# Optimization experiments

Hardware: AMD Instinct MI355X
Metric: run time of the kernel (lower is better)

Reference implementation:

```python
"""Hybrid decoder layer: parallel short-gated-convolution and multi-head latent attention branches.

Inputs:
  x          (BATCH, SEQ, D_MODEL)  residual stream, float32
  c          (BATCH, D_MODEL)       per-sequence conditioning vector, float32
  positions  (BATCH, SEQ)           int32 token positions (rotary phase)
  per-layer parameters with a leading DEPTH axis.
Output:
  (BATCH, SEQ, D_MODEL) updated residual stream.

Per layer:
  shift, scale, gate = adaLN(c)
  h = RMSNorm_pre(x) * (1 + scale) + shift
  one combined input projection h @ W_in -> columns split into
    [conv v | conv B | conv C | conv z | q latent | kv latent | rope key | mla z | merge gate A | merge gate B]
  branch A: y_A = W_A( silu(z_A) * B * causal_dwconv3( C * v ) )
  branch B: MLA (low-rank q / kv latents, decoupled shared rotary key), causal softmax,
            y_B = W_B( silu(z_B) * concat_heads(attn) )
  m = sigmoid(g_A) * y_A + sigmoid(g_B) * y_B
  x = x + gate * RMSNorm_post( m @ W_out )
"""
import jax, jax.numpy as jnp
from jax import lax
import numpy as np

D_MODEL = 1024
BATCH = 16
SEQ = 2048
DEPTH = 1

CONV_WIDTH = D_MODEL
CONV_K = 3
MLA_HEADS = 8
QK_NOPE = 128
QK_ROPE = 64
V_HEAD = 128
Q_LORA = 384
KV_LORA = 256
MLA_WIDTH = MLA_HEADS * V_HEAD
ROPE_THETA = 10000.0
Q_BLOCK = 128
EPS = 1e-6

_SEGMENTS = [CONV_WIDTH, CONV_WIDTH, CONV_WIDTH, CONV_WIDTH,
             Q_LORA, KV_LORA, QK_ROPE, MLA_WIDTH,
             D_MODEL, D_MODEL]
N_IN = int(sum(_SEGMENTS))
SPLIT_POINTS = [int(v) for v in np.cumsum(_SEGMENTS)[:-1]]


def rms_norm(t, g):
    t32 = t.astype(jnp.float32)
    out = t32 * lax.rsqrt(jnp.mean(t32 * t32, axis=-1, keepdims=True) + EPS) * g.astype(jnp.float32)
    return out.astype(t.dtype)


def rope_tables(positions):
    inv_freq = ROPE_THETA ** (-jnp.arange(0, QK_ROPE, 2, dtype=jnp.float32) / QK_ROPE)
    ang = positions.astype(jnp.float32)[..., None] * inv_freq
    return jnp.cos(ang), jnp.sin(ang)


def apply_rope(t, cos, sin):
    half = t.shape[-1] // 2
    t1, t2 = t[..., :half], t[..., half:]
    cos = cos.astype(t.dtype)
    sin = sin.astype(t.dtype)
    return jnp.concatenate([t1 * cos - t2 * sin, t1 * sin + t2 * cos], axis=-1)


def causal_depthwise_conv(u, w):
    k = w.shape[0]
    s = u.shape[1]
    up = jnp.pad(u, ((0, 0), (k - 1, 0), (0, 0)))
    out = up[:, 0:s] * w[0]
    for j in range(1, k):
        out = out + up[:, j:j + s] * w[j]
    return out


def short_conv_branch(a_v, a_b, a_c, a_z, conv_w, w_conv_out):
    y = a_b * causal_depthwise_conv(a_c * a_v, conv_w)
    y = y * jax.nn.silu(a_z)
    return y @ w_conv_out


def causal_mla_attention(q_nope, q_pe, k_nope, k_pe, v):
    s_len = q_nope.shape[1]
    scale = (QK_NOPE + QK_ROPE) ** -0.5
    outs = []
    for i in range(s_len // Q_BLOCK):
        q0, q1 = i * Q_BLOCK, (i + 1) * Q_BLOCK
        sc = (jnp.einsum('bqhd,bkhd->bhqk', q_nope[:, q0:q1], k_nope[:, :q1])
              + jnp.einsum('bqhr,bkr->bhqk', q_pe[:, q0:q1], k_pe[:, :q1]))
        sc = sc.astype(jnp.float32) * scale
        qpos = jnp.arange(q0, q1)[:, None]
        kpos = jnp.arange(q1)[None, :]
        sc = jnp.where(kpos <= qpos, sc, -jnp.inf)
        p = jax.nn.softmax(sc, axis=-1).astype(v.dtype)
        outs.append(jnp.einsum('bhqk,bkhd->bqhd', p, v[:, :q1]))
    return jnp.concatenate(outs, axis=1)


def mla_branch(q_lat, kv_lat, k_rope, b_z, cos, sin, g_q, w_uq, g_kv, w_ukv, w_mla_out):
    bsz, s_len = q_lat.shape[0], q_lat.shape[1]
    q = (rms_norm(q_lat, g_q) @ w_uq).reshape(bsz, s_len, MLA_HEADS, QK_NOPE + QK_ROPE)
    q_nope = q[..., :QK_NOPE]
    q_pe = apply_rope(q[..., QK_NOPE:], cos[:, :, None, :], sin[:, :, None, :])
    kv = (rms_norm(kv_lat, g_kv) @ w_ukv).reshape(bsz, s_len, MLA_HEADS, QK_NOPE + V_HEAD)
    k_nope = kv[..., :QK_NOPE]
    v = kv[..., QK_NOPE:]
    k_pe = apply_rope(k_rope, cos, sin)
    o = causal_mla_attention(q_nope, q_pe, k_nope, k_pe, v).reshape(bsz, s_len, MLA_WIDTH)
    o = o * jax.nn.silu(b_z)
    return o @ w_mla_out


def setup_inputs(seed: int = 0) -> dict:
    key = jax.random.key(seed)
    ks = jax.random.split(key, 20)
    f32 = jnp.float32

    def w(k, shape, fan_in):
        return jax.random.normal(k, shape, f32) * (fan_in ** -0.5)

    def gain(k, shape):
        return 1.0 + 0.01 * jax.random.normal(k, shape, f32)

    x = jax.random.normal(ks[0], (BATCH, SEQ, D_MODEL), f32)
    c = jax.random.normal(ks[1], (BATCH, D_MODEL), f32)
    positions = jnp.broadcast_to(jnp.arange(SEQ, dtype=jnp.int32)[None, :], (BATCH, SEQ))
    return {
        "x": x,
        "c": c,
        "positions": positions,
        "w_ada": w(ks[2], (DEPTH, D_MODEL, 3 * D_MODEL), D_MODEL) * 0.1,
        "b_ada": 0.01 * jax.random.normal(ks[3], (DEPTH, 3 * D_MODEL), f32),
        "g_pre": gain(ks[4], (DEPTH, D_MODEL)),
        "w_in": w(ks[5], (DEPTH, D_MODEL, N_IN), D_MODEL),
        "conv_w": w(ks[6], (DEPTH, CONV_K, CONV_WIDTH), CONV_K),
        "w_conv_out": w(ks[7], (DEPTH, CONV_WIDTH, D_MODEL), CONV_WIDTH),
        "g_q": gain(ks[8], (DEPTH, Q_LORA)),
        "w_uq": w(ks[9], (DEPTH, Q_LORA, MLA_HEADS * (QK_NOPE + QK_ROPE)), Q_LORA),
        "g_kv": gain(ks[10], (DEPTH, KV_LORA)),
        "w_ukv": w(ks[11], (DEPTH, KV_LORA, MLA_HEADS * (QK_NOPE + V_HEAD)), KV_LORA),
        "w_mla_out": w(ks[12], (DEPTH, MLA_WIDTH, D_MODEL), MLA_WIDTH),
        "w_out": w(ks[13], (DEPTH, D_MODEL, D_MODEL), D_MODEL),
        "g_post": gain(ks[14], (DEPTH, D_MODEL)),
    }


def reference(x, c, positions, w_ada, b_ada, g_pre, w_in, conv_w, w_conv_out,
              g_q, w_uq, g_kv, w_ukv, w_mla_out, w_out, g_post):
    cos, sin = rope_tables(positions)
    for l in range(DEPTH):
        mod = c @ w_ada[l] + b_ada[l]
        shift, scale, gate = jnp.split(mod, 3, axis=-1)
        h = rms_norm(x, g_pre[l]) * (1.0 + scale[:, None, :]) + shift[:, None, :]
        proj = h @ w_in[l]
        (a_v, a_b, a_c, a_z, q_lat, kv_lat, k_rope, b_z,
         gate_a, gate_b) = jnp.split(proj, SPLIT_POINTS, axis=-1)
        y_a = short_conv_branch(a_v, a_b, a_c, a_z, conv_w[l], w_conv_out[l])
        y_b = mla_branch(q_lat, kv_lat, k_rope, b_z, cos, sin,
                         g_q[l], w_uq[l], g_kv[l], w_ukv[l], w_mla_out[l])
        m = jax.nn.sigmoid(gate_a) * y_a + jax.nn.sigmoid(gate_b) * y_b
        o = m @ w_out[l]
        x = x + gate[:, None, :] * rms_norm(o, g_post[l])
    return x
```

## Files before the change

kernel.hip:

```cpp
#include <hip/hip_runtime.h>
#include <hip/hip_cooperative_groups.h>
#include <cstdio>
#include <cstdint>
namespace cg = cooperative_groups;
namespace pg8 {
#define PG8_LAS __attribute__((address_space(3)))
typedef unsigned short bf16_t;
typedef short bf16x8 __attribute__((ext_vector_type(8)));
typedef float f32x4 __attribute__((ext_vector_type(4)));
typedef unsigned u32x4 __attribute__((ext_vector_type(4)));
constexpr int BM = 256, BK = 64, HALF = 128, HTB = HALF * BK * 2  , STAGE_BYTES = 8 * HTB, NXCD = 8, WGM = 8;

__host__ __device__ __forceinline__ int lds_byte(int r, int c) { const int st = (r >> 4) * 2 + (c >> 5), rr = r & 15, cc = c & 31, ob = rr * 64 + cc * 2; return st * 1024 + (ob ^ (((ob >> 9) & 1) << 5)); }
__host__ __device__ __forceinline__ void stage_rc(int b, int& R, int& C) { const int st = b / 1024, sb = b % 1024, swz = sb ^ (((sb >> 9) & 1) << 5); R = (st >> 1) * 16 + swz / 64; C = (st & 1) * 32 + (swz % 64) / 2; }
__host__ __device__ __forceinline__ int perm32(int rho) { const int n = rho >> 4, i = rho & 15; return 8 * (i >> 2) + 4 * n + (i & 3); }

struct Unit { int pm, pn; };
struct Gemm { const bf16_t* A; const bf16_t* Bt; int M, N, K; };

struct StaticOrder {
    int nM, nN, nwg, G, c;
    __host__ __device__ void init(int M, int N, int G_, int c_) { nM = M / BM; nN = N / BM; nwg = nM * nN; G = G_; c = c_; }
    __host__ __device__ bool next(int i, Unit& u) const {
        const long L = (long)i * G + c; if (L >= nwg) return false;
// ... 211 lines not shown
                        o1b[0] = a1[0] * c2[0] - b1[0] * c2[1]; o2b[0] = a1[0] * c2[1] + b1[0] * c2[0];
                        o1b[1] = a1[1] * c2[2] - b1[1] * c2[3]; o2b[1] = a1[1] * c2[3] + b1[1] * c2[2];
                        o1b[2] = a1[2] * c3[0] - b1[2] * c3[1]; o2b[2] = a1[2] * c3[1] + b1[2] * c3[0];
                        o1b[3] = a1[3] * c3[2] - b1[3] * c3[3]; o2b[3] = a1[3] * c3[3] + b1[3] * c3[2];
                        bf16_t* base = KPE + (row >> 5) * 2048 + (row & 31) * 8 + (fq & 1) * 256;
                        st16(base + (fq >> 1) * 512, pk8(o1a, o1b)); st16(base + (2 + (fq >> 1)) * 512, pk8(o2a, o2b));
                    }
                } else if (pn < 23) {
                    bf16_t* p = A2 + row * 2048 + 1024 + (pn - 19) * 256 + cb;
                    st16(p, pk8(silu4(a0), silu4(a1))); st16(p + 128, pk8(silu4(b0), silu4(b1)));
                } else {
                    f32x4 r0, r1, s0, s1;
#pragma unroll
                    for (int j = 0; j < 4; ++j) {
                        const float ea0 = 1.0f + __expf(-a0[j]), eb0 = 1.0f + __expf(-b0[j]), ea1 = 1.0f + __expf(-a1[j]), eb1 = 1.0f + __expf(-b1[j]);
                        s0[j] = __builtin_amdgcn_rcpf(eb0); s1[j] = __builtin_amdgcn_rcpf(eb1);
                        r0[j] = eb0 * __builtin_amdgcn_rcpf(ea0); r1[j] = eb1 * __builtin_amdgcn_rcpf(ea1);
                    }
                    st16(R + row * 1024 + (pn - 23) * 128 + cb, pk8(r0, r1)); st16(SB + row * 1024 + (pn - 23) * 128 + cb, pk8(s0, s1));
                }
            }
    }
};

struct EpiConv {
    static constexpr bool PERM = true, AFTER_DRAIN = false, HAS_MID = false; static constexpr int MID_T = 0;
    unsigned char* ws; const float* conv_w;
    __device__ __forceinline__ void mid(AccT&, const Unit&, int, int, int, int) const {}
    __device__ __forceinline__ void operator()(const AccT& acc, const Unit& u, int wr, int wc, int fr_, int fq_) const {
        int fr = fr_, fq = fq_; asm volatile("" : "+v"(fr), "+v"(fq));
        const int c0 = u.pn * 128 + wc * 32 + 8 * fq;
        const bf16_t* const U = (const bf16_t*)(ws + WS_RB); bf16_t* const A2 = (bf16_t*)(ws + WS_A2);
        const f32x4 w0a = *(const f32x4*)(conv_w + c0), w0b = *(const f32x4*)(conv_w + c0 + 4);
        const f32x4 w1a = *(const f32x4*)(conv_w + 1024 + c0), w1b = *(const f32x4*)(conv_w + 1024 + c0 + 4);
        const f32x4 w2a = *(const f32x4*)(conv_w + 2048 + c0), w2b = *(const f32x4*)(conv_w + 2048 + c0 + 4);
#pragma unroll
        for (int ai = 0; ai < 2; ++ai) {
            u32x4 uu[4][3];
#pragma unroll
            for (int m = 0; m < 4; ++m) { const size_t row = (size_t)ROW_OF(ai, m); const int s = (int)(row & 2047); const u32x4 z4 = {0u, 0u, 0u, 0u};
                uu[m][2] = *(const u32x4*)(U + row * 1024 + c0);
                uu[m][1] = s >= 1 ? *(const u32x4*)(U + (row - 1) * 1024 + c0) : z4;
                uu[m][0] = s >= 2 ? *(const u32x4*)(U + (row - 2) * 1024 + c0) : z4; }
#pragma unroll
            for (int m = 0; m < 4; ++m) { const size_t row = (size_t)ROW_OF(ai, m);
                const u32x4 u0 = uu[m][0], u1 = uu[m][1], u2 = uu[m][2];
                const f32x4 ga = acc[ai][0][m][0] * silu4(acc[ai][1][m][0]), gb = acc[ai][0][m][1] * silu4(acc[ai][1][m][1]);
                const f32x4 ca = w0a * (f32x4){bf_lo(u0.x), bf_hi(u0.x), bf_lo(u0.y), bf_hi(u0.y)} + w1a * (f32x4){bf_lo(u1.x), bf_hi(u1.x), bf_lo(u1.y), bf_hi(u1.y)} + w2a * (f32x4){bf_lo(u2.x), bf_hi(u2.x), bf_lo(u2.y), bf_hi(u2.y)};
                const f32x4 cbv = w0b * (f32x4){bf_lo(u0.z), bf_hi(u0.z), bf_lo(u0.w), bf_hi(u0.w)} + w1b * (f32x4){bf_lo(u1.z), bf_hi(u1.z), bf_lo(u1.w), bf_hi(u1.w)} + w2b * (f32x4){bf_lo(u2.z), bf_hi(u2.z), bf_lo(u2.w), bf_hi(u2.w)};
                st16(A2 + row * 2048 + c0, pk8(ga * ca, gb * cbv)); }
            asm volatile("" ::: "memory");
        }
    }
};

struct EpiQUp {
    static constexpr bool PERM = true, AFTER_DRAIN = false, HAS_MID = false; static constexpr int MID_T = 0;
    unsigned char* ws;
    __device__ __forceinline__ void mid(AccT&, const Unit&, int, int, int, int) const {}
    __device__ __forceinline__ void operator()(const AccT& acc, const Unit& u, int wr, int wc, int fr_, int fq_) const {
        int fr = fr_, fq = fq_; asm volatile("" : "+v"(fr), "+v"(fq));
        const int pn = u.pn;
        bf16_t* const QI = (bf16_t*)(ws + WS_QIMG); const float* const ssq_q = (const float*)(ws + WS_SSQ); const float* const rope = (const float*)(ws + WS_ROPE);
        float ssv[2][4];
#pragma unroll
        for (int ai = 0; ai < 2; ++ai)
#pragma unroll
            for (int m = 0; m < 4; ++m) ssv[ai][m] = ssq_q[(size_t)ROW_OF(ai, m)];
#pragma unroll
        for (int aim = 0; aim < 4; ++aim) { const int ai = aim >> 1;
            f32x4 cs[4][4];
            if (pn >= 4) {
#pragma unroll
                for (int m = 2 * (aim & 1); m < 2 * (aim & 1) + 2; ++m) { const f32x4* cp = (const f32x4*)(rope + (size_t)ROW_OF(ai, m) * 64 + 16 * fq);
#pragma unroll
                    for (int j = 0; j < 4; ++j) cs[m][j] = cp[j]; }
            }
#pragma unroll
            for (int m = 2 * (aim & 1); m < 2 * (aim & 1) + 2; ++m) {
                const size_t row = (size_t)ROW_OF(ai, m);
                const float sc = QSCALE * __builtin_amdgcn_rsqf(ssv[ai][m] * (1.0f / QLORA) + EPS);
                const int b = (int)(row >> 11), s = (int)(row & 2047);
                const f32x4 a0 = acc[ai][0][m][0] * sc, a1 = acc[ai][0][m][1] * sc, b0 = acc[ai][1][m][0] * sc, b1 = acc[ai][1][m][1] * sc;
                if (pn < 4) {
                    const int ks = 2 * wc + (fq >> 1), h = fq & 1;
                    bf16_t* p = QI + ((size_t)((b * 8 + 2 * pn) * 64 + (s >> 5))) * 6144 + (ks * 2 + h) * 256 + (s & 31) * 8;
                    st16(p, pk8(a0, a1)); st16(p + (size_t)64 * 6144, pk8(b0, b1));
                } else {
                    const int head = 4 * (pn - 4) + wc;
                    const f32x4 c0 = cs[m][0], c1 = cs[m][1], c2 = cs[m][2], c3 = cs[m][3];
                    f32x4 o1a, o1b, o2a, o2b;
                    o1a[0] = a0[0] * c0[0] - b0[0] * c0[1]; o2a[0] = a0[0] * c0[1] + b0[0] * c0[0];
                    o1a[1] = a0[1] * c0[2] - b0[1] * c0[3]; o2a[1] = a0[1] * c0[3] + b0[1] * c0[2];
                    o1a[2] = a0[2] * c1[0] - b0[2] * c1[1]; o2a[2] = a0[2] * c1[1] + b0[2] * c1[0];
                    o1a[3] = a0[3] * c1[2] - b0[3] * c1[3]; o2a[3] = a0[3] * c1[3] + b0[3] * c1[2];
                    o1b[0] = a1[0] * c2[0] - b1[0] * c2[1]; o2b[0] = a1[0] * c2[1] + b1[0] * c2[0];
                    o1b[1] = a1[1] * c2[2] - b1[1] * c2[3]; o2b[1] = a1[1] * c2[3] + b1[1] * c2[2];
                    o1b[2] = a1[2] * c3[0] - b1[2] * c3[1]; o2b[2] = a1[2] * c3[1] + b1[2] * c3[0];
                    o1b[3] = a1[3] * c3[2] - b1[3] * c3[3]; o2b[3] = a1[3] * c3[3] + b1[3] * c3[2];
                    bf16_t* p = QI + ((size_t)((b * 8 + head) * 64 + (s >> 5))) * 6144 + (fq & 1) * 256 + (s & 31) * 8;
                    st16(p + (8 + (fq >> 1)) * 512, pk8(o1a, o1b)); st16(p + (10 + (fq >> 1)) * 512, pk8(o2a, o2b));
                }
            }
            asm volatile("" ::: "memory");
        }
    }
};

struct EpiKVUp {
    static constexpr bool PERM = true, AFTER_DRAIN = false, HAS_MID = false; static constexpr int MID_T = 0;
    unsigned char* ws;
    __device__ __forceinline__ void mid(AccT&, const Unit&, int, int, int, int) const {}
    __device__ __forceinline__ void operator()(const AccT& acc, const Unit& u, int wr, int wc, int fr_, int fq_) const {
        int fr = fr_, fq = fq_; asm volatile("" : "+v"(fr), "+v"(fq));
        const int pn = u.pn;
        bf16_t* const KN = (bf16_t*)(ws + WS_RA); bf16_t* const VI = (bf16_t*)(ws + WS_VIMG); const float* const ssq_kv = (const float*)(ws + WS_SSQ) + T;
        float ssv[2][4];
#pragma unroll
        for (int ai = 0; ai < 2; ++ai)
#pragma unroll
            for (int m = 0; m < 4; ++m) ssv[ai][m] = ssq_kv[(size_t)ROW_OF(ai, m)];
#pragma unroll
        for (int ai = 0; ai < 2; ++ai)
#pragma unroll
            for (int m = 0; m < 4; ++m) {
                const size_t row = (size_t)ROW_OF(ai, m);
                const float sc = __builtin_amdgcn_rsqf(ssv[ai][m] * (1.0f / KVLORA) + EPS);
                const int b = (int)(row >> 11), s = (int)(row & 2047);
                const f32x4 a0 = acc[ai][0][m][0] * sc, a1 = acc[ai][0][m][1] * sc, b0 = acc[ai][1][m][0] * sc, b1 = acc[ai][1][m][1] * sc;
                if (pn < 4) {
                    const int ks = 2 * wc + (fq >> 1), h = fq & 1;
                    bf16_t* p = KN + ((size_t)((b * 8 + 2 * pn) * 64 + (s >> 5))) * 4096 + (ks * 2 + h) * 256 + (s & 31) * 8;
                    st16(p, pk8(a0, a1)); st16(p + (size_t)64 * 4096, pk8(b0, b1));
                } else {
                    bf16_t* p = VI + ((size_t)((b * 8 + 2 * (pn - 4)) * 256 + (s >> 3))) * 1024 + wc * 256 + (s & 7) * 32 + 8 * fq;
                    st16(p, pk8(a0, a1)); st16(p + (size_t)256 * 1024, pk8(b0, b1));
                }
            }
    }
};

struct EpiMerge {
    static constexpr bool PERM = true, AFTER_DRAIN = false, HAS_MID = true; static constexpr int MID_T = 16;
    unsigned char* ws; float* out;
    __device__ __forceinline__ void mid(AccT& acc, const Unit& u, int wr, int wc, int fr_, int fq_) const {
        int fr = fr_, fq = fq_; asm volatile("" : "+v"(fr), "+v"(fq));
        const bf16_t* const R = (const bf16_t*)out;
        u32x4 w[2][4][2];
#pragma unroll
        for (int ai = 0; ai < 2; ++ai)
#pragma unroll
            for (int m = 0; m < 4; ++m)
#pragma unroll
                for (int bj = 0; bj < 2; ++bj) w[ai][m][bj] = __builtin_nontemporal_load((const u32x4*)(R + (size_t)ROW_OF(ai, m) * 1024 + u.pn * 256 + bj * 128 + wc * 32 + 8 * fq));
#pragma unroll
        for (int ai = 0; ai < 2; ++ai)
#pragma unroll
            for (int m = 0; m < 4; ++m)
#pragma unroll
                for (int bj = 0; bj < 2; ++bj) { const u32x4 v = w[ai][m][bj];
                    acc[ai][bj][m][0] *= (f32x4){bf_lo(v.x), bf_hi(v.x), bf_lo(v.y), bf_hi(v.y)};
                    acc[ai][bj][m][1] *= (f32x4){bf_lo(v.z), bf_hi(v.z), bf_lo(v.w), bf_hi(v.w)}; }
        asm volatile("" ::: "memory");
    }
    __device__ __forceinline__ void operator()(const AccT& acc, const Unit& u, int wr, int wc, int fr_, int fq_) const {
        int fr = fr_, fq = fq_; asm volatile("" : "+v"(fr), "+v"(fq));
        const bf16_t* const SB = (const bf16_t*)out + (size_t)T * 1024; bf16_t* const M = (bf16_t*)(ws + WS_RA);
        u32x4 w[2][4][2];
#pragma unroll
        for (int ai = 0; ai < 2; ++ai)
#pragma unroll
            for (int m = 0; m < 4; ++m)
#pragma unroll
                for (int bj = 0; bj < 2; ++bj) w[ai][m][bj] = __builtin_nontemporal_load((const u32x4*)(SB + (size_t)ROW_OF(ai, m) * 1024 + u.pn * 256 + bj * 128 + wc * 32 + 8 * fq));
#pragma unroll
        for (int ai = 0; ai < 2; ++ai)
#pragma unroll
            for (int m = 0; m < 4; ++m)
#pragma unroll
                for (int bj = 0; bj < 2; ++bj) { const u32x4 v = w[ai][m][bj];
                    const size_t off = (size_t)ROW_OF(ai, m) * 1024 + u.pn * 256 + bj * 128 + wc * 32 + 8 * fq;
                    const f32x4 v0 = acc[ai][bj][m][0] * (f32x4){bf_lo(v.x), bf_hi(v.x), bf_lo(v.y), bf_hi(v.y)};
                    const f32x4 v1 = acc[ai][bj][m][1] * (f32x4){bf_lo(v.z), bf_hi(v.z), bf_lo(v.w), bf_hi(v.w)};
                    st16c(M + off, pk8(v0, v1)); }
    }
};

struct EpiOut {
    static constexpr bool PERM = true, AFTER_DRAIN = false, HAS_MID = false; static constexpr int MID_T = 0;
    unsigned char* ws;
    __device__ __forceinline__ void mid(AccT&, const Unit&, int, int, int, int) const {}
    __device__ __forceinline__ void operator()(const AccT& acc, const Unit& u, int wr, int wc, int fr_, int fq_) const {
        int fr = fr_, fq = fq_; asm volatile("" : "+v"(fr), "+v"(fq));
#pragma unroll
        for (int ai = 0; ai < 2; ++ai)
#pragma unroll
            for (int m = 0; m < 4; ++m) {
                const size_t row = (size_t)ROW_OF(ai, m);
                bf16_t* const O = (bf16_t*)(ws + WS_RB); float* const ssq_o = (float*)(ws + WS_SSQ) + 2 * T;
                float s = 0.f;
#pragma unroll
                for (int bj = 0; bj < 2; ++bj) {
                    const f32x4 v0 = acc[ai][bj][m][0], v1 = acc[ai][bj][m][1];
                    s += sumsq4(v0) + sumsq4(v1);
                    st16c(O + row * 1024 + u.pn * 256 + bj * 128 + wc * 32 + 8 * fq, pk8(v0, v1));
                }
                s += __shfl_xor(s, 16); s += __shfl_xor(s, 32);
                if (fq == 0) atomicAdd(ssq_o + row, s);
            }
    }
};

__device__ __forceinline__ float wave_sum(float v) {
#pragma unroll
    for (int o = 1; o < 64; o <<= 1) v += __shfl_xor(v, o);
    return v;
}
__device__ __forceinline__ void transpose_item(const float* W, int ldw, int k0, int srcn0, bf16_t* WT, int ldk, int dstrow0, int dstk0, const float* ksc, LAS float* scr, int lane) {
    float tv[32];
#pragma unroll
    for (int i = 0; i < 32; ++i) { const int kk = 2 * i + (lane >> 5); tv[i] = 0.f;
        if (srcn0 >= 0) { tv[i] = __builtin_nontemporal_load(W + (size_t)(k0 + kk) * ldw + srcn0 + (lane & 31)); } }
#pragma unroll
    for (int i = 0; i < 32; ++i) { const int kk = 2 * i + (lane >> 5); float v = tv[i]; if (srcn0 >= 0 && ksc) v *= ksc[k0 + kk];
        scr[kk * 33 + (lane & 31)] = v; }
    asm volatile("s_waitcnt lgkmcnt(0)" ::: "memory");
    const int c = lane & 7;
#pragma unroll
    for (int j = 0; j < 4; ++j) { const int n = (lane >> 3) + 8 * j; const LAS float* s = scr + (8 * c) * 33 + n;
        u32x4 o; o.x = pk2(s[0 * 33], s[1 * 33]); o.y = pk2(s[2 * 33], s[3 * 33]); o.z = pk2(s[4 * 33], s[5 * 33]); o.w = pk2(s[6 * 33], s[7 * 33]);
        *(u32x4*)(WT + (size_t)(dstrow0 + n) * ldk + dstk0 + 8 * c) = o; }
    asm volatile("s_waitcnt lgkmcnt(0)" ::: "memory");
}
__device__ __forceinline__ int win_src(int vg) {
    const int tnew = vg >> 3, tile = tnew < 8 ? tnew : (tnew < 23 ? tnew + 8 : tnew - 15), half = (vg >> 2) & 1, wc = vg & 3;
    if (tile < 8) return (half ? 2048 : 0) + 128 * tile + 32 * wc;
    if (tile < 16) return (half ? 3072 : 1024) + 128 * (tile - 8) + 32 * wc;
    if (tile == 16) return 4096 + 32 * (vg & 7);
    if (tile == 17) return half ? 4480 + 32 * wc : 4352 + 32 * wc;
    if (tile == 18) return wc < 2 ? 4608 + 64 * half + 32 * wc : (wc == 2 ? 4736 + 32 * half : -1);
    if (tile < 23) return 4800 + 256 * (tile - 19) + 32 * (vg & 7);
    return (half ? 6848 : 5824) + 128 * (tile - 23) + 32 * wc;
}
__device__ __forceinline__ int wuq_src(int vg) {
    const int tile = vg >> 3;
    if (tile < 4) { const int col = vg * 32; return (col >> 7) * 192 + (col & 127); }
    const int half = (vg >> 2) & 1, wc = vg & 3; return (4 * (tile - 4) + wc) * 192 + 128 + 32 * half;
}
__device__ __forceinline__ int wukv_src(int vg) {
    const int col = vg * 32;
    if (col < 1024) return (col >> 7) * 256 + (col & 127);
    const int c2 = col - 1024; return (c2 >> 7) * 256 + 128 + (c2 & 127);
}

struct Ptrs {
    const float *x, *c, *w_ada, *b_ada, *g_pre, *w_in, *conv_w, *w_conv_out, *g_q, *w_uq, *g_kv, *w_ukv, *w_mla_out, *w_out, *g_post; const int* positions;
    float* out; unsigned char* ws;
};

__device__ __forceinline__ void phase0(const Ptrs& P, LAS unsigned char* lds, int G) {
    const int tid = threadIdx.x, lane = tid & 63, wave = __builtin_amdgcn_readfirstlane(tid >> 6);
    const int gt = blockIdx.x * 512 + tid, NGT = G * 512;
    if (blockIdx.x < 96) { LAS float* cl = (LAS float*)lds; LAS float* red = (LAS float*)(lds + 65536); float* mod = (float*)(P.ws + WS_MOD);
      for (int i = tid; i < 16384; i += 512) cl[i] = P.c[i];
      __syncthreads();
      for (int item = blockIdx.x; item < 96; item += G) {
          const int n0 = item * 32, kh = lane >> 5, col = lane & 31; float acc[16];
#pragma unroll
          for (int b = 0; b < 16; ++b) acc[b] = 0.f;
#pragma unroll 8
          for (int it = 0; it < 64; ++it) { const int k = wave * 128 + 2 * it + kh; const float wv = __builtin_nontemporal_load(P.w_ada + (size_t)k * 3072 + n0 + col);
#pragma unroll
              for (int b = 0; b < 16; ++b) acc[b] += cl[b * 1024 + k] * wv; }
#pragma unroll
          for (int b = 0; b < 16; ++b) { acc[b] += __shfl_xor(acc[b], 32); if (lane < 32) red[(wave * 16 + b) * 32 + col] = acc[b]; }
          __syncthreads();
          { const int b = tid >> 5, c2 = tid & 31; float sm = P.b_ada[n0 + c2];
#pragma unroll
            for (int w = 0; w < 8; ++w) sm += red[(w * 16 + b) * 32 + c2];
            mod[b * 3072 + n0 + c2] = sm; }
          __syncthreads();
      } }
    if (blockIdx.x < 96) {
        asm volatile("s_waitcnt vmcnt(0)" ::: "memory"); __syncthreads();
        if (tid == 0) { __builtin_amdgcn_fence(__ATOMIC_RELEASE, "agent"); asm volatile("s_waitcnt vmcnt(0)" ::: "memory");
            __hip_atomic_fetch_add((unsigned*)(P.ws + WS_BAR) + 3520, 1u, __ATOMIC_RELAXED, __HIP_MEMORY_SCOPE_AGENT); }
    }
    float* ssq = (float*)(P.ws + WS_SSQ);
    for (int i = gt; i < 3 * T; i += NGT) ssq[i] = 0.f;
    { float* rope = (float*)(P.ws + WS_ROPE);
      for (int i = gt; i < T * 32; i += NGT) { const int row = i >> 5, j = i & 31;
          const float inv = exp2f(-(float)j * (13.287712379549449f / 32.0f));
          const float ang = (float)P.positions[row] * inv;
          const double rev = (double)ang * 0.15915494309189535; const float fr = (float)(rev - rint(rev));
          float sn, cs; { const float a = fr * 6.283185307179586f; sn = __sinf(a); cs = __cosf(a); }
          *(f32x2_t*)(rope + (size_t)i * 2) = (f32x2_t){cs, sn}; } }
    __syncthreads();
    { LAS float* scr = (LAS float*)(lds + wave * 16384);
      const int first = G > 128 ? 96 : 0;
      const int gw = ((int)blockIdx.x - first) * 8 + wave, NGW = (G - first) * 8;
      bf16_t* WIN = (bf16_t*)(P.ws + WS_WIN); bf16_t* WM = (bf16_t*)(P.ws + WS_WM); bf16_t* WUQ = (bf16_t*)(P.ws + WS_WUQ); bf16_t* WUKV = (bf16_t*)(P.ws + WS_WUKV); bf16_t* WOUT = (bf16_t*)(P.ws + WS_WOUT);
      constexpr int I_IN = 16 * 248, I_M = 32 * 32, I_UQ = 6 * 48, I_UKV = 4 * 64, I_OUT = 16 * 32, NITEMS = I_IN + I_M + I_UQ + I_UKV + I_OUT;
      if ((int)blockIdx.x >= first)
      for (int it = gw; it < NITEMS; it += NGW) {
          int r = it;
          if (r < I_IN) { const int kb = r / 248, vg = r % 248; transpose_item(P.w_in, NIN, kb * 64, win_src(vg), WIN, 1024, vg * 32, kb * 64, nullptr, scr, lane); continue; } r -= I_IN;
          if (r < I_M) { const int kb = r >> 5, nb = r & 31; if (kb < 16) transpose_item(P.w_conv_out, 1024, kb * 64, nb * 32, WM, 2048, nb * 32, kb * 64, nullptr, scr, lane);
                         else transpose_item(P.w_mla_out, 1024, (kb - 16) * 64, nb * 32, WM, 2048, nb * 32, kb * 64, nullptr, scr, lane); continue; } r -= I_M;
          if (r < I_UQ) { const int kb = r / 48, vg = r % 48; transpose_item(P.w_uq, 1536, kb * 64, wuq_src(vg), WUQ, QLORA, vg * 32, kb * 64, P.g_q, scr, lane); continue; } r -= I_UQ;
          if (r < I_UKV) { const int kb = r >> 6, vg = r & 63; transpose_item(P.w_ukv, 2048, kb * 64, wukv_src(vg), WUKV, KVLORA, vg * 32, kb * 64, P.g_kv, scr, lane); continue; } r -= I_UKV;
          { const int kb = r >> 5, nb = r & 31; transpose_item(P.w_out, 1024, kb * 64, nb * 32, WOUT, 1024, nb * 32, kb * 64, nullptr, scr, lane); }
      } }
}

__device__ __forceinline__ void phase1(const Ptrs& P, int G) {
    const int tid = threadIdx.x, lane = tid & 63, wave = tid >> 6;
    const int gw = blockIdx.x * 8 + wave, NGW = G * 8;
    const float* mod = (const float*)(P.ws + WS_MOD); bf16_t* H = (bf16_t*)(P.ws + WS_H);
    if (tid == 0) {
        unsigned* cnt = (unsigned*)(P.ws + WS_BAR) + 3520; const unsigned want = G < 96 ? (unsigned)G : 96u; unsigned sp = 0;
        while (__hip_atomic_load(cnt, __ATOMIC_RELAXED, __HIP_MEMORY_SCOPE_AGENT) < want) { __builtin_amdgcn_s_sleep(2); if (++sp > (1u << 22)) break; }
        __builtin_amdgcn_fence(__ATOMIC_ACQUIRE, "agent"); asm volatile("s_waitcnt vmcnt(0)" ::: "memory");
    }
    __syncthreads();
    for (int row0 = gw; row0 < T; row0 += 2 * NGW) {
        f32x4 v[2][4]; float s[2] = {0.f, 0.f};
#pragma unroll
        for (int r = 0; r < 2; ++r) { const int row = row0 + r * NGW; if (row < T) { const f32x4* xr = (const f32x4*)(P.x + (size_t)row * DM) + lane;
#pragma unroll
            for (int j = 0; j < 4; ++j) v[r][j] = __builtin_nontemporal_load(xr + 64 * j); } }
#pragma unroll
        for (int r = 0; r < 2; ++r) { const int row = row0 + r * NGW; if (row < T) {
#pragma unroll
            for (int j = 0; j < 4; ++j) s[r] += sumsq4(v[r][j]);
            const int b = row >> 11;
            const float rstd = __builtin_amdgcn_rsqf(wave_sum(s[r]) * (1.0f / DM) + EPS);
            u32x2* o8 = (u32x2*)(H + (size_t)row * DM) + lane;
#pragma unroll
            for (int j = 0; j < 4; ++j) {
                const int col = 256 * j + 4 * lane;
                const f32x4 g = *(const f32x4*)(P.g_pre + col), sh = *(const f32x4*)(mod + b * 3072 + col), sc = *(const f32x4*)(mod + b * 3072 + 1024 + col);
                const f32x4 h = v[r][j] * rstd * g * (sc + 1.0f) + sh;
                u32x2 w; w.x = pk2(h[0], h[1]); w.y = pk2(h[2], h[3]); o8[64 * j] = w;
            } } }
    }
}

__device__ __forceinline__ void conv_pass(const Ptrs& P, int G) {
    const int gt = blockIdx.x * 512 + threadIdx.x, NGT = G * 512;
    const bf16_t* U = (const bf16_t*)(P.ws + WS_RB); bf16_t* A2 = (bf16_t*)(P.ws + WS_A2);
    for (int i = gt; i < T * 128; i += NGT) {
        const int row = i >> 7, c0 = (i & 127) * 8, s = row & 2047;
        const u32x4 z4 = {0u, 0u, 0u, 0u};
        const u32x4 u2 = *(const u32x4*)(U + (size_t)row * 1024 + c0);
        const u32x4 u1 = s >= 1 ? *(const u32x4*)(U + (size_t)(row - 1) * 1024 + c0) : z4;
        const u32x4 u0 = s >= 2 ? *(const u32x4*)(U + (size_t)(row - 2) * 1024 + c0) : z4;
        const u32x4 gz = *(const u32x4*)(A2 + (size_t)row * 2048 + c0);
        const f32x4 w0a = *(const f32x4*)(P.conv_w + c0), w0b = *(const f32x4*)(P.conv_w + c0 + 4);
        const f32x4 w1a = *(const f32x4*)(P.conv_w + 1024 + c0), w1b = *(const f32x4*)(P.conv_w + 1024 + c0 + 4);
        const f32x4 w2a = *(const f32x4*)(P.conv_w + 2048 + c0), w2b = *(const f32x4*)(P.conv_w + 2048 + c0 + 4);
        f32x4 ya, yb;
#define CV(W, k) (k == 0 ? bf_lo(W.x) : k == 1 ? bf_hi(W.x) : k == 2 ? bf_lo(W.y) : k == 3 ? bf_hi(W.y) : k == 4 ? bf_lo(W.z) : k == 5 ? bf_hi(W.z) : k == 6 ? bf_lo(W.w) : bf_hi(W.w))
#pragma unroll
        for (int k = 0; k < 4; ++k) {
            ya[k] = CV(gz, k) * (w0a[k] * CV(u0, k) + w1a[k] * CV(u1, k) + w2a[k] * CV(u2, k));
            yb[k] = CV(gz, (k + 4)) * (w0b[k] * CV(u0, (k + 4)) + w1b[k] * CV(u1, (k + 4)) + w2b[k] * CV(u2, (k + 4)));
        }
#undef CV
        *(u32x4*)(A2 + (size_t)row * 2048 + c0) = pk8(ya, yb);
    }
}

__device__ __forceinline__ void final_pass(const Ptrs& P, int G) {
    const int gt = blockIdx.x * 512 + threadIdx.x, NGT = G * 512;
    const bf16_t* O = (const bf16_t*)(P.ws + WS_RB); const float* ssq_o = (const float*)(P.ws + WS_SSQ) + 2 * T; const float* mod = (const float*)(P.ws + WS_MOD);
    for (int i0 = gt; i0 < T * 128; i0 += 4 * NGT) {
        u32x4 o[4]; f32x4 xa[4], xb[4]; float sq[4];
#pragma unroll
        for (int j = 0; j < 4; ++j) { const int i = i0 + j * NGT; if (i < T * 128) { const int row = i >> 7, c0 = (i & 127) * 8;
            o[j] = *(const u32x4*)(O + (size_t)row * 1024 + c0); xa[j] = *(const f32x4*)(P.x + (size_t)row * DM + c0); xb[j] = *(const f32x4*)(P.x + (size_t)row * DM + c0 + 4); sq[j] = ssq_o[row]; } }
#pragma unroll
        for (int j = 0; j < 4; ++j) { const int i = i0 + j * NGT; if (i < T * 128) { const int row = i >> 7, c0 = (i & 127) * 8, b = row >> 11;
            const float rstd = __builtin_amdgcn_rsqf(sq[j] * (1.0f / DM) + EPS);
            const f32x4 ga = *(const f32x4*)(mod + b * 3072 + 2048 + c0) * *(const f32x4*)(P.g_post + c0), gb = *(const f32x4*)(mod + b * 3072 + 2048 + c0 + 4) * *(const f32x4*)(P.g_post + c0 + 4);
            const f32x4 oa = {bf_lo(o[j].x), bf_hi(o[j].x), bf_lo(o[j].y), bf_hi(o[j].y)}, ob = {bf_lo(o[j].z), bf_hi(o[j].z), bf_lo(o[j].w), bf_hi(o[j].w)};
            __builtin_nontemporal_store(xa[j] + ga * oa * rstd, (f32x4*)(P.out + (size_t)row * DM + c0));
            __builtin_nontemporal_store(xb[j] + gb * ob * rstd, (f32x4*)(P.out + (size_t)row * DM + c0 + 4)); } }
    }
}

constexpr int ATT_STAGE = 40960;
__device__ __forceinline__ bf16x8 lds_rd16(LAS const unsigned char* p) { return *(LAS const bf16x8*)p; }
__device__ __forceinline__ float max3f_(float a, float b, float c) { float r; asm("v_max3_f32 %0, %1, %2, %3" : "=v"(r) : "v"(a), "v"(b), "v"(c)); return r; }
__device__ __forceinline__ v4i16_t lds_tr(LAS const unsigned char* p) { return __builtin_amdgcn_ds_read_tr16_b64_v4i16((LAS v4i16_t*)p); }

__device__ __forceinline__ void attn_phase(const Ptrs& P, LAS unsigned char* lds, int vcu) {
    const int tid = threadIdx.x, lane = tid & 63, wid = __builtin_amdgcn_readfirstlane(tid >> 6), r32 = lane & 31, hi = lane >> 5;
    const bf16_t* QI = (const bf16_t*)(P.ws + WS_QIMG); const bf16_t* KN = (const bf16_t*)(P.ws + WS_RA); const bf16_t* KPE = (const bf16_t*)(P.ws + WS_KPE); const bf16_t* VI = (const bf16_t*)(P.ws + WS_VIMG);
    bf16_t* A2 = (bf16_t*)(P.ws + WS_A2);
    const int bh = vcu >> 1, b = bh >> 3, head = bh & 7;
    const bf16_t* kn_b = KN + (size_t)bh * 64 * 4096 + lane * 8; const bf16_t* kpe_b = KPE + (size_t)b * 64 * 2048 + lane * 8; const bf16_t* v_b = VI + (size_t)bh * 256 * 1024 + lane * 8;
    LAS unsigned char* const wz = lds + 2 * ATT_STAGE + wid * 8192;
    const int vb = 24576 + (4 * hi + ((lane & 15) >> 2)) * 64 + ((lane >> 4) & 1) * 32 + (lane & 3) * 8;
#define ISSUE_TILE(t, st) do { _Pragma("unroll") for (int i_ = 0; i_ < 5; ++i_) { const int c_ = wid * 5 + i_; \
        const bf16_t* g_ = c_ < 16 ? kn_b + (size_t)(t) * 8192 + c_ * 512 : (c_ < 24 ? kpe_b + (size_t)(t) * 4096 + (c_ - 16) * 512 : v_b + (size_t)(t) * 8192 + (c_ - 24) * 512); \
        __builtin_amdgcn_global_load_lds((const unsigned*)g_, (LAS unsigned*)(lds + (st) * ATT_STAGE + c_ * 1024), 16, 0, 0); } } while (0)
#define QB_OF(ui) ((vcu & 1) ? ((ui) == 0 ? 5 : (ui) == 1 ? 2 : (ui) == 2 ? 4 : 3) : ((ui) == 0 ? 7 : (ui) == 1 ? 0 : (ui) == 2 ? 6 : 1))
#define LOAD_QF(qw_) do { const bf16_t* qp = QI + ((size_t)(bh * 64 + ((qw_) >> 5))) * 6144 + lane * 8; \
        _Pragma("unroll") for (int ks = 0; ks < 12; ++ks) qf[ks] = *(const bf16x8*)(qp + ks * 512); } while (0)
    bf16x8 qf[12];
    ISSUE_TILE(0, 0);
    LOAD_QF(QB_OF(0) * 256 + 32 * wid);
    for (int ui = 0; ui < 4; ++ui) {
        const int qb = QB_OF(ui);
        const int q0 = qb * 256, NT = 4 * (qb + 1), qw = q0 + 32 * wid;
        { const bf16_t* zsrc = A2 + (size_t)(b * SEQ + qw) * 2048 + 1024 + head * 128;
          int lp = lane; asm volatile("" : "+v"(lp));
#pragma unroll
          for (int c = 0; c < 8; ++c) { const int r = c * 4 + (lp >> 4), k = (lp & 15) ^ (r & 15);
              __builtin_amdgcn_global_load_lds((const unsigned*)(zsrc + (size_t)r * 2048 + k * 8), (LAS unsigned*)(wz + c * 1024), 16, 0, 0); } }
        f32x16 o[4];
#pragma unroll
        for (int d = 0; d < 4; ++d)
#pragma unroll
            for (int i = 0; i < 16; ++i) o[d][i] = 0.f;
        float mrun = 0.f, lrun = 0.f; f32x16 negmv;
#pragma unroll
        for (int i = 0; i < 16; ++i) negmv[i] = 0.f;
        for (int t = 0; t < NT; ++t) {
            asm volatile("s_waitcnt vmcnt(0)" ::: "memory");
            __syncthreads();
            if (t + 1 < NT) ISSUE_TILE(t + 1, (t + 1) & 1); else if (ui + 1 < 4) ISSUE_TILE(0, 0);
            if (64 * t <= qw) {
                LAS const unsigned char* st = lds + (t & 1) * ATT_STAGE;
                f32x16 p0, p1;
#define KOFF0(ks) ((ks) < 8 ? (ks) * 1024 : 16384 + ((ks) - 8) * 1024)
#define KOFF1(ks) ((ks) < 8 ? (8 + (ks)) * 1024 : 16384 + (4 + (ks) - 8) * 1024)
                { constexpr int PD = 4;
                  bf16x8 ka[12], kb[12];
#pragma unroll
                  for (int ks = 0; ks < PD; ++ks) { ka[ks] = lds_rd16(st + KOFF0(ks) + lane * 16); kb[ks] = lds_rd16(st + KOFF1(ks) + lane * 16); }
                  __builtin_amdgcn_sched_barrier(0);
#pragma unroll
                  for (int ks = 0; ks < 12; ++ks) {
                      if (ks + PD < 12) { ka[ks + PD] = lds_rd16(st + KOFF0(ks + PD) + lane * 16); kb[ks + PD] = lds_rd16(st + KOFF1(ks + PD) + lane * 16); }
                      p0 = __builtin_amdgcn_mfma_f32_32x32x16_bf16(ka[ks], qf[ks], ks == 0 ? negmv : p0, 0, 0, 0);
                      p1 = __builtin_amdgcn_mfma_f32_32x32x16_bf16(kb[ks], qf[ks], ks == 0 ? negmv : p1, 0, 0, 0);
                      __builtin_amdgcn_sched_barrier(0);
                  } }
#undef KOFF0
#undef KOFF1
                if (64 * t + 63 > qw) {
                    const int qa = qw + r32 - 64 * t - 4 * hi;
#pragma unroll
                    for (int i = 0; i < 16; ++i) { const int kv = (i & 3) + 8 * (i >> 2); if (kv > qa) p0[i] = -INFINITY; if (kv + 32 > qa) p1[i] = -INFINITY; }
                }
                float rm = max3f_(p0[0], p1[0], p0[1]);
                rm = max3f_(rm, p1[1], p0[2]);
#pragma unroll
                for (int i = 2; i < 15; ++i) rm = max3f_(rm, p1[i], p0[i + 1]);
                rm = fmaxf(rm, p1[15]);
                { auto rr = __builtin_amdgcn_permlane32_swap(__float_as_uint(rm), __float_as_uint(rm), false, false); rm = fmaxf(__uint_as_float(rr[0]), __uint_as_float(rr[1])); }
                if (t == 0 || __any(rm > 8.0f)) {
                    const float dl = t == 0 ? rm : fmaxf(rm, 0.f), alpha = __builtin_amdgcn_exp2f(-dl);
                    mrun = (t == 0 ? 0.f : mrun) + dl;
#pragma unroll
                    for (int i = 0; i < 16; ++i) { p0[i] -= dl; p1[i] -= dl; negmv[i] = -mrun; }
                    if (t != 0) { lrun *= alpha;
#pragma unroll
                        for (int d = 0; d < 4; ++d)
#pragma unroll
                            for (int i = 0; i < 16; ++i) o[d][i] *= alpha;
                    }
                }
                float ls = 0.f;
#pragma unroll
                for (int s = 0; s < 4; ++s) {
                    float e[8];
#pragma unroll
                    for (int j = 0; j < 8; ++j) { e[j] = __builtin_amdgcn_exp2f(s < 2 ? p0[8 * (s & 1) + j] : p1[8 * (s & 1) + j]); }
                    ls += ((e[0] + e[1]) + (e[2] + e[3])) + ((e[4] + e[5]) + (e[6] + e[7]));
                    u32x4 pw; pw.x = pk2(e[0], e[1]); pw.y = pk2(e[2], e[3]); pw.z = pk2(e[4], e[5]); pw.w = pk2(e[6], e[7]);
                    const bf16x8 pb = __builtin_bit_cast(bf16x8, pw);
#pragma unroll
                    for (int d = 0; d < 4; ++d) {
                        const v4i16_t lo = lds_tr(st + vb + ((2 * s) * 4 + d) * 512), hv = lds_tr(st + vb + ((2 * s + 1) * 4 + d) * 512);
                        const bf16x8 va = {lo[0], lo[1], lo[2], lo[3], hv[0], hv[1], hv[2], hv[3]};
                        o[d] = __builtin_amdgcn_mfma_f32_32x32x16_bf16(va, pb, o[d], 0, 0, 0);
                    }
                }
                lrun += ls;
            }
        }
        { auto rr = __builtin_amdgcn_permlane32_swap(__float_as_uint(lrun), __float_as_uint(lrun), false, false); lrun = __uint_as_float(rr[0]) + __uint_as_float(rr[1]); }
        if (ui + 1 < 4) LOAD_QF(QB_OF(ui + 1) * 256 + 32 * wid);
        const float inv = 1.0f / lrun;
        int rq = r32; asm volatile("" : "+v"(rq));
#pragma unroll
        for (int d = 0; d < 4; ++d)
#pragma unroll
            for (int g = 0; g < 4; ++g) {
                LAS u32x2* zp = (LAS u32x2*)(wz + (rq * 16 + ((4 * d + g) ^ (rq & 15))) * 16 + 8 * hi);
                const u32x2 z = *zp;
                u32x2 w; w.x = pk2(o[d][4 * g] * inv * bf_lo(z.x), o[d][4 * g + 1] * inv * bf_hi(z.x)); w.y = pk2(o[d][4 * g + 2] * inv * bf_lo(z.y), o[d][4 * g + 3] * inv * bf_hi(z.y));
                *zp = w;
            }
        { bf16_t* obase = A2 + (size_t)(b * SEQ + qw) * 2048 + 1024 + head * 128;
          int ln = lane; asm volatile("" : "+v"(ln));
#pragma unroll
          for (int i = 0; i < 8; ++i) { const int r = i * 4 + (ln >> 4), k = (ln & 15) ^ (r & 15);
              const u32x4 v = *(LAS const u32x4*)(wz + (i * 64 + ln) * 16);
              *(u32x4*)(obase + (size_t)r * 2048 + k * 8) = v; } }
    }
#undef ISSUE_TILE
#undef QB_OF
#undef LOAD_QF
    asm volatile("s_waitcnt vmcnt(0)" ::: "memory");
    __syncthreads();
}

#define XB_TMO      128
#define XB_XCNT(j)  (256  + 64 * (j))
#define XB_XSUB(j)  (1280 + 64 * (j))
#define XB_XGEN(j)  (2304 + 64 * (j))
#define XB_TOP      3328
#define XB_TOPGEN   3392
#define XCD_BAR_WORDS 3456
#define XB_SPIN_CAP (1u << 18)

__device__ __forceinline__ unsigned xb_ld(unsigned* p)              { return __hip_atomic_load(p, __ATOMIC_RELAXED, __HIP_MEMORY_SCOPE_AGENT); }
__device__ __forceinline__ unsigned xb_add(unsigned* p, unsigned v) { return __hip_atomic_fetch_add(p, v, __ATOMIC_RELAXED, __HIP_MEMORY_SCOPE_AGENT); }
__device__ __forceinline__ unsigned xb_xcc_id() { return (unsigned)__builtin_amdgcn_s_getreg((3 << 11) | 20) & 0xFu; }
#define XB_SPIN(cond, bar) do { unsigned _sp = 0; while (cond) { __builtin_amdgcn_s_sleep(1); \
    if ((++_sp & 255u) == 0u) { if (xb_ld(&(bar)[XB_TMO])) break; if (_sp > XB_SPIN_CAP) { atomicAdd(&(bar)[XB_TMO], 1u); break; } } } } while (0)

struct XcdBarrier {
    unsigned* bar; unsigned x;
    volatile LAS unsigned* st;
};

// ... 138 lines not shown
```

Before: 1.120 ms.

## Compute post-RMSNorm statistics in final pass instead of GEMM-epilogue atomics

```diff
diff --git a/kernel.hip b/kernel.hip
--- a/kernel.hip
+++ b/kernel.hip
@@ -387,7 +387,7 @@
 #pragma unroll
             for (int m = 0; m < 4; ++m)
 #pragma unroll
-                for (int bj = 0; bj < 2; ++bj) w[ai][m][bj] = __builtin_nontemporal_load((const u32x4*)(R + (size_t)ROW_OF(ai, m) * 1024 + u.pn * 256 + bj * 128 + wc * 32 + 8 * fq));
+                for (int bj = 0; bj < 2; ++bj) w[ai][m][bj] = *(const u32x4*)(R + (size_t)ROW_OF(ai, m) * 1024 + u.pn * 256 + bj * 128 + wc * 32 + 8 * fq);
 #pragma unroll
         for (int ai = 0; ai < 2; ++ai)
 #pragma unroll
@@ -407,7 +407,7 @@
 #pragma unroll
             for (int m = 0; m < 4; ++m)
 #pragma unroll
-                for (int bj = 0; bj < 2; ++bj) w[ai][m][bj] = __builtin_nontemporal_load((const u32x4*)(SB + (size_t)ROW_OF(ai, m) * 1024 + u.pn * 256 + bj * 128 + wc * 32 + 8 * fq));
+                for (int bj = 0; bj < 2; ++bj) w[ai][m][bj] = *(const u32x4*)(SB + (size_t)ROW_OF(ai, m) * 1024 + u.pn * 256 + bj * 128 + wc * 32 + 8 * fq);
 #pragma unroll
         for (int ai = 0; ai < 2; ++ai)
 #pragma unroll
@@ -427,21 +427,15 @@
     __device__ __forceinline__ void mid(AccT&, const Unit&, int, int, int, int) const {}
     __device__ __forceinline__ void operator()(const AccT& acc, const Unit& u, int wr, int wc, int fr_, int fq_) const {
         int fr = fr_, fq = fq_; asm volatile("" : "+v"(fr), "+v"(fq));
+        bf16_t* const O = (bf16_t*)(ws + WS_RB);
 #pragma unroll
         for (int ai = 0; ai < 2; ++ai)
 #pragma unroll
             for (int m = 0; m < 4; ++m) {
                 const size_t row = (size_t)ROW_OF(ai, m);
-                bf16_t* const O = (bf16_t*)(ws + WS_RB); float* const ssq_o = (float*)(ws + WS_SSQ) + 2 * T;
-                float s = 0.f;
-#pragma unroll
-                for (int bj = 0; bj < 2; ++bj) {
-                    const f32x4 v0 = acc[ai][bj][m][0], v1 = acc[ai][bj][m][1];
-                    s += sumsq4(v0) + sumsq4(v1);
-                    st16c(O + row * 1024 + u.pn * 256 + bj * 128 + wc * 32 + 8 * fq, pk8(v0, v1));
-                }
-                s += __shfl_xor(s, 16); s += __shfl_xor(s, 32);
-                if (fq == 0) atomicAdd(ssq_o + row, s);
+#pragma unroll
+                for (int bj = 0; bj < 2; ++bj)
+                    st16c(O + row * 1024 + u.pn * 256 + bj * 128 + wc * 32 + 8 * fq, pk8(acc[ai][bj][m][0], acc[ai][bj][m][1]));
             }
     }
 };
@@ -607,20 +601,29 @@
 }
 
 __device__ __forceinline__ void final_pass(const Ptrs& P, int G) {
-    const int gt = blockIdx.x * 512 + threadIdx.x, NGT = G * 512;
-    const bf16_t* O = (const bf16_t*)(P.ws + WS_RB); const float* ssq_o = (const float*)(P.ws + WS_SSQ) + 2 * T; const float* mod = (const float*)(P.ws + WS_MOD);
-    for (int i0 = gt; i0 < T * 128; i0 += 4 * NGT) {
-        u32x4 o[4]; f32x4 xa[4], xb[4]; float sq[4];
-#pragma unroll
-        for (int j = 0; j < 4; ++j) { const int i = i0 + j * NGT; if (i < T * 128) { const int row = i >> 7, c0 = (i & 127) * 8;
-            o[j] = *(const u32x4*)(O + (size_t)row * 1024 + c0); xa[j] = *(const f32x4*)(P.x + (size_t)row * DM + c0); xb[j] = *(const f32x4*)(P.x + (size_t)row * DM + c0 + 4); sq[j] = ssq_o[row]; } }
-#pragma unroll
-        for (int j = 0; j < 4; ++j) { const int i = i0 + j * NGT; if (i < T * 128) { const int row = i >> 7, c0 = (i & 127) * 8, b = row >> 11;
-            const float rstd = __builtin_amdgcn_rsqf(sq[j] * (1.0f / DM) + EPS);
-            const f32x4 ga = *(const f32x4*)(mod + b * 3072 + 2048 + c0) * *(const f32x4*)(P.g_post + c0), gb = *(const f32x4*)(mod + b * 3072 + 2048 + c0 + 4) * *(const f32x4*)(P.g_post + c0 + 4);
-            const f32x4 oa = {bf_lo(o[j].x), bf_hi(o[j].x), bf_lo(o[j].y), bf_hi(o[j].y)}, ob = {bf_lo(o[j].z), bf_hi(o[j].z), bf_lo(o[j].w), bf_hi(o[j].w)};
-            __builtin_nontemporal_store(xa[j] + ga * oa * rstd, (f32x4*)(P.out + (size_t)row * DM + c0));
-            __builtin_nontemporal_store(xb[j] + gb * ob * rstd, (f32x4*)(P.out + (size_t)row * DM + c0 + 4)); } }
+    const int tid = threadIdx.x, lane = tid & 63, wave = tid >> 6;
+    const int gw = blockIdx.x * 8 + wave, NGW = G * 8;
+    const bf16_t* O = (const bf16_t*)(P.ws + WS_RB); const float* mod = (const float*)(P.ws + WS_MOD);
+    f32x4 gp[4];
+#pragma unroll
+    for (int j = 0; j < 4; ++j) gp[j] = *(const f32x4*)(P.g_post + 256 * j + 4 * lane);
+    for (int row0 = gw; row0 < T; row0 += 2 * NGW) {
+        u32x2 ov[2][4]; f32x4 xv[2][4], gt[2][4];
+#pragma unroll
+        for (int r = 0; r < 2; ++r) { const int row = row0 + r * NGW; if (row < T) { const int b = row >> 11;
+            const u32x2* op = (const u32x2*)(O + (size_t)row * DM) + lane; const f32x4* xr = (const f32x4*)(P.x + (size_t)row * DM) + lane;
+#pragma unroll
+            for (int j = 0; j < 4; ++j) { ov[r][j] = op[64 * j]; xv[r][j] = xr[64 * j]; gt[r][j] = *(const f32x4*)(mod + b * 3072 + 2048 + 256 * j + 4 * lane); } } }
+#pragma unroll
+        for (int r = 0; r < 2; ++r) { const int row = row0 + r * NGW; if (row < T) {
+            f32x4 of[4]; float s = 0.f;
+#pragma unroll
+            for (int j = 0; j < 4; ++j) { of[j] = (f32x4){bf_lo(ov[r][j].x), bf_hi(ov[r][j].x), bf_lo(ov[r][j].y), bf_hi(ov[r][j].y)}; s += sumsq4(of[j]); }
+            const float rstd = __builtin_amdgcn_rsqf(wave_sum(s) * (1.0f / DM) + EPS);
+            f32x4* outp = (f32x4*)(P.out + (size_t)row * DM) + lane;
+#pragma unroll
+            for (int j = 0; j < 4; ++j) __builtin_nontemporal_store(xv[r][j] + gt[r][j] * gp[j] * of[j] * rstd, outp + 64 * j);
+        } }
     }
 }
 
```

New measurement: 1.102 ms. About the same (-1.6%).
